# Kernel tuning notes

Measured on AMD Instinct MI355X. Metric: run time of the kernel, lower is better.

The kernel has to match this reference:

```python
"""Two layers of a hybrid autoregressive decoder trunk.

Each layer (pre-RMSNorm before every sub-layer, plain residual adds):
  h += 1/2 * SwiGLU_1(norm(h))                       (macaron half-step FFN)
  h += W_o( sig(g_conv) * ConvBranch + sig(g_attn) * MoBABranch )   (Griffin-style gated merge)
  h += 1/2 * SwiGLU_2(norm(h))                       (macaron half-step FFN)
  h += sigmoid(norm(h) @ W_pg) * (p[i] @ W_pp)       (per-layer input embedding)
final RMSNorm.

Inputs:  x (BATCH, SEQ, D_MODEL) f32, p (DEPTH, BATCH, SEQ, 256) f32,
         positions (BATCH, SEQ) int32, plus stacked per-layer weights.
Output:  (BATCH, SEQ, D_MODEL).
"""
import jax, jax.numpy as jnp
from jax import lax

D_MODEL = 1024
BATCH = 4
SEQ = 4096
DEPTH = 2

PLE_DIM = 256
N_HEADS = 8
HEAD_DIM = 64
ATTN_WIDTH = N_HEADS * HEAD_DIM
CONV_WIDTH = D_MODEL // 2
CONV_K = 3
D_FF = 2816
BLOCK = 256
TOP_K = 3
Q_CHUNK = 64
ROPE_THETA = 10000.0
EPS = 1e-6
IN_COLS = 3 * CONV_WIDTH + 3 * ATTN_WIDTH + 2 * D_MODEL


def rmsnorm(x, g):
    xf = x.astype(jnp.float32)
    y = xf * lax.rsqrt(jnp.mean(xf * xf, axis=-1, keepdims=True) + EPS)
    return (y * g.astype(jnp.float32)).astype(x.dtype)


def swiglu(u, w_gate, w_up, w_down):
    return (jax.nn.silu(u @ w_gate) * (u @ w_up)) @ w_down


def rope(x, positions):
    half = HEAD_DIM // 2
    inv_freq = ROPE_THETA ** (-jnp.arange(half, dtype=jnp.float32) / half)
    ang = positions.astype(jnp.float32)[:, :, None] * inv_freq
    cos = jnp.cos(ang)[:, :, None, :]
    sin = jnp.sin(ang)[:, :, None, :]
    xf = x.astype(jnp.float32)
    x1, x2 = xf[..., :half], xf[..., half:]
    out = jnp.concatenate([x1 * cos - x2 * sin, x2 * cos + x1 * sin], axis=-1)
    return out.astype(x.dtype)


def short_conv_mixer(b_gate, c_gate, xc, conv_w):
    u = c_gate * xc
    s = u.shape[1]
    up = jnp.pad(u, ((0, 0), (CONV_K - 1, 0), (0, 0)))
    conv = up[:, 0:s] * conv_w[0]
    for j in range(1, CONV_K):
        conv = conv + up[:, j:j + s] * conv_w[j]
    return b_gate * conv


def moba_attention(q, k, v):
    b, h, s, dh = q.shape
    nb = max(-(-s // BLOCK), TOP_K)
    pad = nb * BLOCK - s
    kp = jnp.pad(k, ((0, 0), (0, 0), (0, pad), (0, 0)))
    vp = jnp.pad(v, ((0, 0), (0, 0), (0, pad), (0, 0)))
    kb = kp.reshape(b, h, nb, BLOCK, dh)
    vb = vp.reshape(b, h, nb, BLOCK, dh)
    kmean = jnp.mean(kb.astype(jnp.float32), axis=3).astype(k.dtype)
    scale = HEAD_DIM ** -0.5
    bi = jnp.arange(b)[:, None, None, None]
    hi = jnp.arange(h)[None, :, None, None]
    n_chunks = s // Q_CHUNK

    def chunk(c):
        start = c * Q_CHUNK
        blk = start // BLOCK
        qc = lax.dynamic_slice_in_dim(q, start, Q_CHUNK, axis=2)
        gate = jnp.einsum('bhqd,bhnd->bhqn', qc, kmean).astype(jnp.float32)
        gate = jnp.where(jnp.arange(nb) < blk, gate, -jnp.inf)
        _, idx = lax.top_k(gate, TOP_K)
        k_sel = kb[bi, hi, idx]
        v_sel = vb[bi, hi, idx]
        s_sel = jnp.einsum('bhqd,bhqjkd->bhqjk', qc, k_sel).astype(jnp.float32) * scale
        slot_ok = jnp.arange(TOP_K) < blk
        s_sel = jnp.where(slot_ok[:, None], s_sel, -jnp.inf).reshape(b, h, Q_CHUNK, TOP_K * BLOCK)
        k_own = lax.dynamic_slice_in_dim(kp, blk * BLOCK, BLOCK, axis=2)
        v_own = lax.dynamic_slice_in_dim(vp, blk * BLOCK, BLOCK, axis=2)
        s_own = jnp.einsum('bhqd,bhkd->bhqk', qc, k_own).astype(jnp.float32) * scale
        qpos = start + jnp.arange(Q_CHUNK)
        kpos = blk * BLOCK + jnp.arange(BLOCK)
        s_own = jnp.where(kpos[None, :] <= qpos[:, None], s_own, -jnp.inf)
        probs = jax.nn.softmax(jnp.concatenate([s_sel, s_own], axis=-1), axis=-1).astype(v.dtype)
        p_sel = probs[..., :TOP_K * BLOCK].reshape(b, h, Q_CHUNK, TOP_K, BLOCK)
        p_own = probs[..., TOP_K * BLOCK:]
        return (jnp.einsum('bhqjk,bhqjkd->bhqd', p_sel, v_sel)
                + jnp.einsum('bhqk,bhkd->bhqd', p_own, v_own))

    outs = lax.map(chunk, jnp.arange(n_chunks))
    return outs.transpose(1, 2, 0, 3, 4).reshape(b, h, s, dh)


def token_mixing(u, positions, w_in, conv_w, w_conv_out, w_attn_out, w_o):
    b, s, _ = u.shape
    proj = u @ w_in
    cuts = [CONV_WIDTH, 2 * CONV_WIDTH, 3 * CONV_WIDTH,
            3 * CONV_WIDTH + ATTN_WIDTH, 3 * CONV_WIDTH + 2 * ATTN_WIDTH,
            3 * CONV_WIDTH + 3 * ATTN_WIDTH, 3 * CONV_WIDTH + 3 * ATTN_WIDTH + D_MODEL]
    b_gate, c_gate, xc, q, k, v, g_conv, g_attn = jnp.split(proj, cuts, axis=-1)
    y_conv = short_conv_mixer(b_gate, c_gate, xc, conv_w) @ w_conv_out
    q = rope(q.reshape(b, s, N_HEADS, HEAD_DIM), positions).transpose(0, 2, 1, 3)
    k = rope(k.reshape(b, s, N_HEADS, HEAD_DIM), positions).transpose(0, 2, 1, 3)
    v = v.reshape(b, s, N_HEADS, HEAD_DIM).transpose(0, 2, 1, 3)
    o = moba_attention(q, k, v).transpose(0, 2, 1, 3).reshape(b, s, ATTN_WIDTH)
    y_attn = o @ w_attn_out
    merged = jax.nn.sigmoid(g_conv) * y_conv + jax.nn.sigmoid(g_attn) * y_attn
    return merged @ w_o


def _w(key, shape, fan_in):
    return jax.random.normal(key, shape, jnp.float32) * (fan_in ** -0.5)


def _gain(key, shape):
    return 1.0 + 0.02 * jax.random.normal(key, shape, jnp.float32)


def setup_inputs(seed: int = 0) -> dict:
    key = jax.random.key(seed)
    ks = jax.random.split(key, 24)
    offsets = jax.random.randint(ks[2], (BATCH, 1), 0, 1024, dtype=jnp.int32)
    positions = (offsets + jnp.arange(SEQ, dtype=jnp.int32)[None, :]).astype(jnp.int32)
    return {
        "x": jax.random.normal(ks[0], (BATCH, SEQ, D_MODEL), jnp.float32),
        "p": jax.random.normal(ks[1], (DEPTH, BATCH, SEQ, PLE_DIM), jnp.float32),
        "positions": positions,
        "w_in": _w(ks[3], (DEPTH, D_MODEL, IN_COLS), D_MODEL),
        "conv_w": _w(ks[4], (DEPTH, CONV_K, CONV_WIDTH), CONV_K),
        "w_conv_out": _w(ks[5], (DEPTH, CONV_WIDTH, D_MODEL), CONV_WIDTH),
        "w_attn_out": _w(ks[6], (DEPTH, ATTN_WIDTH, D_MODEL), ATTN_WIDTH),
        "w_o": _w(ks[7], (DEPTH, D_MODEL, D_MODEL), D_MODEL),
        "ffn1_gate": _w(ks[8], (DEPTH, D_MODEL, D_FF), D_MODEL),
        "ffn1_up": _w(ks[9], (DEPTH, D_MODEL, D_FF), D_MODEL),
        "ffn1_down": _w(ks[10], (DEPTH, D_FF, D_MODEL), D_FF),
        "ffn2_gate": _w(ks[11], (DEPTH, D_MODEL, D_FF), D_MODEL),
        "ffn2_up": _w(ks[12], (DEPTH, D_MODEL, D_FF), D_MODEL),
        "ffn2_down": _w(ks[13], (DEPTH, D_FF, D_MODEL), D_FF),
        "norm_ffn1": _gain(ks[14], (DEPTH, D_MODEL)),
        "norm_mix": _gain(ks[15], (DEPTH, D_MODEL)),
        "norm_ffn2": _gain(ks[16], (DEPTH, D_MODEL)),
        "norm_ple": _gain(ks[17], (DEPTH, D_MODEL)),
        "w_ple_gate": _w(ks[18], (DEPTH, D_MODEL, D_MODEL), D_MODEL),
        "w_ple_proj": _w(ks[19], (DEPTH, PLE_DIM, D_MODEL), PLE_DIM),
        "norm_final": _gain(ks[20], (D_MODEL,)),
    }


def reference(x, p, positions, w_in, conv_w, w_conv_out, w_attn_out, w_o,
              ffn1_gate, ffn1_up, ffn1_down, ffn2_gate, ffn2_up, ffn2_down,
              norm_ffn1, norm_mix, norm_ffn2, norm_ple, w_ple_gate, w_ple_proj,
              norm_final):
    h = x
    for i in range(DEPTH):
        h = h + 0.5 * swiglu(rmsnorm(h, norm_ffn1[i]), ffn1_gate[i], ffn1_up[i], ffn1_down[i])
        h = h + token_mixing(rmsnorm(h, norm_mix[i]), positions, w_in[i], conv_w[i],
                             w_conv_out[i], w_attn_out[i], w_o[i])
        h = h + 0.5 * swiglu(rmsnorm(h, norm_ffn2[i]), ffn2_gate[i], ffn2_up[i], ffn2_down[i])
        h = h + jax.nn.sigmoid(rmsnorm(h, norm_ple[i]) @ w_ple_gate[i]) * (p[i] @ w_ple_proj[i])
    return rmsnorm(h, norm_final)
```

## Files before the change

kernel.hip:

```cpp
#include <hip/hip_runtime.h>
#include <hip/hip_cooperative_groups.h>
#include <cstdio>
#include <cstdint>

#ifndef MK_ONE_LAUNCH
#define MK_ONE_LAUNCH 1
#endif

#define LAS __attribute__((address_space(3)))
#define GAS __attribute__((address_space(1)))
typedef unsigned short bf16_t;
typedef short bf16x8 __attribute__((ext_vector_type(8)));
typedef float f32x4 __attribute__((ext_vector_type(4)));
typedef float f32x2 __attribute__((ext_vector_type(2)));
typedef unsigned u32x4 __attribute__((ext_vector_type(4)));
typedef unsigned u32x2 __attribute__((ext_vector_type(2)));

constexpr int M = 16384, DM = 1024, FF = 2816, NGU = 2 * FF, NIN = 5120, SEQ = 4096, NBATCH = 4, NHEAD = 8, HD = 64, CW = 512, AW = 512, PLED = 256, DEPTH = 2, NBLK = 16;
constexpr float EPS = 1e-6f;
constexpr float LOG2E = 1.4426950408889634f;
constexpr float C2 = 0.125f * LOG2E;

constexpr size_t MiB = 1u << 20;
constexpr size_t WS_CTL = 0, CTL_ZERO_BYTES = 1 * MiB;
// ... 237 lines not shown
#pragma unroll
            for (int ai = 0; ai < 2; ++ai)
#pragma unroll
                for (int m = 0; m < 4; ++m) { ROWGROUP_BEGIN(r, row0 + ai * HALF + m * 16); const float rs = rstd_at(ssq, r);
#pragma unroll
                    for (int bj = 0; bj < 2; ++bj) { f32x4 v0 = acc[ai][bj][m][0] * rs, v1 = acc[ai][bj][m][1] * rs;
                        if (gate) {
#pragma unroll
                            for (int i = 0; i < 4; ++i) { v0[i] = sigmoidf_(v0[i]); v1[i] = sigmoidf_(v1[i]); } }
                        stg<u32x4>(dst, (unsigned)(r * ldc + colt + bj * HALF + cw) * 2u, pack8(v0, v1)); } }
        }
    }
};

struct EpiMerge {
    static constexpr bool PERM = true, AFTER_DRAIN = false, CARRY = true;
    const bf16_t *SGC, *SGA; bf16_t* MG;
    __device__ __forceinline__ void operator()(AccRef acc, const Unit& u, int wr, int wc, int fr, int fq) const {
        const int row0 = u.pm * BM + wr * 64 + fr, col0 = u.pn * BM + wc * 32 + 8 * fq;
#pragma unroll
        for (int ai = 0; ai < 2; ++ai)
#pragma unroll
            for (int m = 0; m < 4; ++m) { ROWGROUP_BEGIN(r, row0 + ai * HALF + m * 16);
#pragma unroll
                for (int bj = 0; bj < 2; ++bj) { const unsigned off = (unsigned)(r * DM + col0 + bj * HALF) * 2u;
                    f32x4 sa0, sa1; unpack8(ldg<u32x4>(SGA, off), sa0, sa1);
#pragma unroll
                    for (int i = 0; i < 4; ++i) { sa0[i] = fmaxf(sa0[i], 1e-30f); sa1[i] = fmaxf(sa1[i], 1e-30f); }
                    if (u.seg == 0) { f32x4 sc0, sc1; unpack8(ldg<u32x4>(SGC, off), sc0, sc1);
#pragma unroll
                        for (int i = 0; i < 4; ++i) { acc[ai][bj][m][0][i] *= sc0[i] / sa0[i]; acc[ai][bj][m][1][i] *= sc1[i] / sa1[i]; }
                    } else stg<u32x4>(MG, off, pack8(acc[ai][bj][m][0] * sa0, acc[ai][bj][m][1] * sa1)); } }
    }
};

template <int MODE> struct EpiRes {
    static constexpr bool PERM = true, AFTER_DRAIN = true, CARRY = false;
    const float* hin; float* hout; bf16_t* HB; float* ssq_out; float scale; const float* ssq_in; const bf16_t* T2;
    __device__ __forceinline__ void fused(AccRef acc, const Unit& u, int wr, int wc, int fr, int fq, LAS unsigned char* lds, int wid, int lane) const {
        LAS float* P = (LAS float*)lds;
        const int row0 = u.pm * BM + wr * 64 + fr, col0 = u.pn * BM + wc * 32 + 8 * fq;
#pragma unroll
        for (int ai = 0; ai < 2; ++ai)
#pragma unroll
            for (int m = 0; m < 4; ++m) { ROWGROUP_BEGIN(r, row0 + ai * HALF + m * 16); float q = 0.f;
                float rs = 1.f; if (MODE == 1) rs = rstd_at(ssq_in, r);
#pragma unroll
                for (int bj = 0; bj < 2; ++bj) { const unsigned e = (unsigned)(r * DM + col0 + bj * HALF);
                    const f32x4 h0 = ldg<f32x4>(hin, e * 4u), h1 = ldg<f32x4>(hin, e * 4u + 16u);
                    f32x4 y0, y1;
                    if (MODE == 0) { y0 = h0 + acc[ai][bj][m][0] * scale; y1 = h1 + acc[ai][bj][m][1] * scale; }
                    else { f32x4 t0, t1; unpack8(ldg<u32x4>(T2, e * 2u), t0, t1);
#pragma unroll
                        for (int i = 0; i < 4; ++i) { y0[i] = h0[i] + sigmoidf_(acc[ai][bj][m][0][i] * rs) * t0[i]; y1[i] = h1[i] + sigmoidf_(acc[ai][bj][m][1][i] * rs) * t1[i]; } }
                    stg<f32x4>(hout, e * 4u, y0); stg<f32x4>(hout, e * 4u + 16u, y1);
                    stg<u32x4>(HB, e * 2u, pack8(y0, y1));
                    q += (y0[0] * y0[0] + y0[1] * y0[1]) + (y0[2] * y0[2] + y0[3] * y0[3]) + (y1[0] * y1[0] + y1[1] * y1[1]) + (y1[2] * y1[2] + y1[3] * y1[3]); }
                q += shx(q, 16, lane); q += shx(q, 32, lane);
                if (fq == 0) P[(ai * HALF + wr * 64 + m * 16 + fr) * 4 + wc] = q; }
        asm volatile("s_waitcnt lgkmcnt(0)" ::: "memory"); __builtin_amdgcn_s_barrier(); asm volatile("" ::: "memory");
        const int t = wid * 64 + lane;
        if (t < 256) { const f32x4 p = *(const LAS f32x4*)(P + 4 * t); ssq_out[(size_t)(u.pm * BM + t) * 4 + u.pn] = (p.x + p.y) + (p.z + p.w); }
        asm volatile("s_waitcnt lgkmcnt(0)" ::: "memory"); __builtin_amdgcn_s_barrier(); asm volatile("" ::: "memory");
    }
};
}

#include <hip/hip_bf16.h>
#include <cmath>
namespace moba {
using bf16=__hip_bfloat16;
using bf16x8=__attribute__((ext_vector_type(8)))short;
using s16x4=__attribute__((ext_vector_type(4)))short;
using f32x16=__attribute__((ext_vector_type(16)))float;
using u32x4=__attribute__((ext_vector_type(4)))unsigned;
constexpr int BATCH=4,NHEAD=8,SEQ=4096,D=64,DM=NHEAD*D;
constexpr int NW=8,QBLK=32,QB=QBLK*NW,KVBLK=64,NQB=SEQ/QB;
constexpr int ATTN_PITCH=DM, ATTN_UNIT_ROWS=QB;
__device__ __forceinline__ int crow(int r,int hi){return (r&3)+8*(r>>2)+4*hi;}
#define SBAR() __builtin_amdgcn_sched_barrier(0)
__device__ __forceinline__ void cmask(f32x16&p0,f32x16&p1,int jb,int qrel,int hi){
  const float NEG=-INFINITY; int kb=64*jb+4*hi;
  #pragma unroll
  for(int r=0;r<16;++r){int kv=kb+(r&3)+8*(r>>2); if(kv>qrel)p0[r]=NEG; if(kv+32>qrel)p1[r]=NEG;}
}

constexpr int NSLOT=3, SLOTB=8192;
constexpr int LDS_K=0, LDS_V=NSLOT*SLOTB, LDS_WS=2*NSLOT*SLOTB, LDS_OST=LDS_WS+NW*64*4, LDS_KS=LDS_OST+NW*4096, LDS_BYTES=LDS_KS+4096;
constexpr float C2=0.125f*1.4426950408889634f;
__device__ __forceinline__ void glds16(const void*gsrc,unsigned lds_dst){unsigned keep;
  asm volatile("s_mov_b32 %0, m0\n\ts_mov_b32 m0, %2\n\ts_nop 0\n\tglobal_load_lds_dwordx4 %1, off\n\ts_mov_b32 m0, %0":"=&s"(keep):"v"(gsrc),"s"(lds_dst):"memory");}
__device__ __forceinline__ float max3f(float a,float b,float c){float r;asm("v_max3_f32 %0, %1, %2, %3":"=v"(r):"v"(a),"v"(b),"v"(c));return r;}
__device__ __forceinline__ float max2f(float a,float b){float r;asm("v_max_f32_e32 %0, %1, %2":"=v"(r):"v"(a),"v"(b));return r;}
__device__ __forceinline__ float fadd_s(float a,float b){float r;asm("v_add_f32_e32 %0, %1, %2":"=v"(r):"v"(a),"v"(b));return r;}
__device__ __forceinline__ float fsub_s(float a,float b){float r;asm("v_sub_f32_e32 %0, %1, %2":"=v"(r):"v"(a),"v"(b));return r;}
typedef float f32x2_t __attribute__((ext_vector_type(2))); typedef __bf16 bf16x2_t __attribute__((ext_vector_type(2)));
__device__ __forceinline__ unsigned cvtpk_s(float lo,float hi){f32x2_t v={lo,hi};bf16x2_t b=__builtin_convertvector(v,bf16x2_t);return __builtin_bit_cast(unsigned,b);}
#define WAIT_BAR(N) asm volatile("s_waitcnt vmcnt(" #N ") lgkmcnt(0)\n\ts_barrier":::"memory")

__device__ __forceinline__ void qkt(f32x16&p0,f32x16&p1,const char*Kslot,const bf16x8*qr,int r32,int hi){
  const char*kb=Kslot+hi*1024+r32*16;
  #pragma unroll
  for(int d0=0;d0<4;++d0){
    const bf16x8 b0=*reinterpret_cast<const bf16x8*>(kb+d0*2048);
    const bf16x8 b1=*reinterpret_cast<const bf16x8*>(kb+d0*2048+512);
    if(d0==0){p0=__builtin_amdgcn_mfma_f32_32x32x16_bf16(b0,qr[0],f32x16{},0,0,0);p1=__builtin_amdgcn_mfma_f32_32x32x16_bf16(b1,qr[0],f32x16{},0,0,0);}
    else{p0=__builtin_amdgcn_mfma_f32_32x32x16_bf16(b0,qr[d0],p0,0,0,0);p1=__builtin_amdgcn_mfma_f32_32x32x16_bf16(b1,qr[d0],p1,0,0,0);}}
// ... 172 lines not shown
    pw0=(u32x4){PKW(pB0,0),PKW(pB0,2),PKW(pB0,4),PKW(pB0,6)};pw1=(u32x4){PKW(pB0,8),PKW(pB0,10),PKW(pB0,12),PKW(pB0,14)};pw2=(u32x4){PKW(pB1,0),PKW(pB1,2),PKW(pB1,4),PKW(pB1,6)};pw3=(u32x4){PKW(pB1,8),PKW(pB1,10),PKW(pB1,12),PKW(pB1,14)};
    SBAR(); pv(o,vb0+sl_cur,PAF(0),PAF(1),PAF(2),PAF(3)); }
  #undef PKW
  #undef PAF
  #undef VFR
  #undef PIN
  #undef MX3
  #undef GAPA
  #undef GAPB
  #undef EX
  #undef VRD
  #undef KRD
  #undef STEP
  #undef ENDW
  {auto rr=__builtin_amdgcn_permlane32_swap(__float_as_uint(l_reg),__float_as_uint(l_reg),false,false);l_reg=__uint_as_float(rr[0])+__uint_as_float(rr[1]);}
  if(hi==0)wsf[32+r32]=l_reg;asm volatile("s_waitcnt lgkmcnt(0)":::"memory");
  float rli[16];
  #pragma unroll
  for(int r=0;r<16;++r)rli[r]=__builtin_amdgcn_rcpf(wsf[32+crow(r,hi)]);
  bf16*Ow=O+(rowbase+q0+wid*QBLK)*DM+h*D;
  { bf16*stg=(bf16*)(shm+LDS_OST)+wid*2048;
    #pragma unroll
    for(int r=0;r<16;++r){const int orow=crow(r,hi);
      #pragma unroll
      for(int d0=0;d0<2;++d0)stg[orow*64+d0*32+r32]=__float2bfloat16(o[d0][r]*rli[r]);}
    asm volatile("s_waitcnt lgkmcnt(0)":::"memory");
    #pragma unroll
    for(int i=0;i<4;++i){const int row=i*8+(lane>>3),ch=lane&7; const u32x4 v=*(const u32x4*)(stg+row*64+ch*8); ATTN_STORE16(Ow+(long)row*DM+ch*8,v);} }
  asm volatile("s_waitcnt lgkmcnt(0)\n\ts_barrier":::"memory");
  #undef DMA_K
  #undef DMA_V
  #undef KT
  #undef CMASK
  #undef START
  #undef RESC
  #undef ROT
}
constexpr int ATTN_LDS_BYTES=LDS_BYTES;
template<int THRL=8> __device__ __forceinline__ void attn_phase(char*lds,const bf16*Q,const bf16*K,const bf16*V,bf16*O,const float*KSUM,int vcu,int G,int wave_s){
  for(int p=vcu;p<BATCH*NHEAD*8;p+=G){
    #pragma unroll 1
    for(int k=0;k<2;++k){ const int bh=p>>3,s=p&7,qb=k?s:15-s; attn_unit<THRL>(bh>>3,bh&7,qb,Q,K,V,O,KSUM,lds,wave_s); }
  }
}
#undef SBAR
#undef WAIT_BAR
}

__device__ __forceinline__ float wave_sum(float v, int lane) {
#pragma unroll
    for (int o = 1; o < 64; o <<= 1) v += shx(v, o, lane);
    return v;
}
__device__ __forceinline__ void transpose_item(const float* W, int Ksrc, int Nsrc, const float* gain, bf16_t* WT, int k0, int n0, int drow0, LAS float* scr, int lane) {
#pragma unroll 8
    for (int i = 0; i < 32; ++i) { const int kk = 2 * i + (lane >> 5); float v = W[(size_t)(k0 + kk) * Nsrc + n0 + (lane & 31)]; if (gain) v *= gain[k0 + kk]; scr[kk * 33 + (lane & 31)] = v; }
    LDS_WAIT(); asm volatile("" ::: "memory");
    const int c = lane & 7;
#pragma unroll
    for (int j = 0; j < 4; ++j) { const int n = (lane >> 3) + 8 * j; const LAS float* s = scr + (8 * c) * 33 + n;
        u32x4 o; o.x = pk2(s[0 * 33], s[1 * 33]); o.y = pk2(s[2 * 33], s[3 * 33]); o.z = pk2(s[4 * 33], s[5 * 33]); o.w = pk2(s[6 * 33], s[7 * 33]);
        *(u32x4*)(WT + (size_t)(drow0 + n) * Ksrc + k0 + 8 * c) = o; }
    LDS_WAIT(); asm volatile("" ::: "memory");
}
__device__ __forceinline__ int win_drow(int c) {
    if (c < 512) return c;
    if (c < 1024) { const int ch = c - 512; return 512 + (ch >> 7) * 256 + (ch & 127); }
    if (c < 1536) { const int ch = c - 1024; return 512 + (ch >> 7) * 256 + 128 + (ch & 127); }
    if (c < 2560) { const int base = c < 2048 ? 1536 : 2048; const int cq = c - base, head = cq >> 6, half = (cq >> 5) & 1; return base + (head >> 2) * 256 + half * 128 + (head & 3) * 32; }
    return c;
}
__device__ __forceinline__ int gu_drow(int c, int isup) { return (c >> 7) * 256 + isup * 128 + (c & 127); }

struct Args { const float* in[21]; float* out; unsigned char* ws; int ph_lo, ph_hi; };

constexpr int TBL_OFF = MISC_OFF + 128;
__device__ __forceinline__ const float* in_ptr(LAS unsigned char* lds, int k) {
    const LAS unsigned* t = (const LAS unsigned*)(lds + TBL_OFF) + 2 * k; unsigned lo = t[0], hi = t[1];
    lo = __builtin_amdgcn_readfirstlane(lo); hi = __builtin_amdgcn_readfirstlane(hi);
    return (const float*)(GAS const float*)(((unsigned long long)hi << 32) | lo);
}
__device__ __forceinline__ unsigned char* launder(unsigned char* p) { size_t z = 0; asm volatile("" : "+s"(z)); return p + z; }

constexpr int I_GU = 16 * 88, I_D = 44 * 32, I_IN = 16 * 160, I_C = 8 * 32, I_O = 16 * 32, I_PP = 4 * 32;
constexpr int ITEMS_L = 6 * I_GU + I_IN + 2 * I_C + 2 * I_O + I_PP;
static_assert(I_GU == I_D && ITEMS_L == 12672, "item counts");

__device__ __forceinline__ void p0_weights(LAS unsigned char* lds, bf16_t* Wb, LAS float* scr, int gw, int NGW, int lane) {
    for (int gi = gw; gi < 2 * ITEMS_L; gi += NGW) {
        const int L = gi >= ITEMS_L ? 1 : 0; int r = gi - L * ITEMS_L; bf16_t* WL = Wb + (size_t)L * WL_ELEMS;
        if (r < 4 * I_GU) { const int which = r / I_GU; r -= which * I_GU; const int kb = r / 88, nb = r % 88; const int ffn = which >> 1, isup = which & 1;
            const float* src = in_ptr(lds, (ffn ? 11 : 8) + isup) + (size_t)L * DM * FF; const float* gn = in_ptr(lds, ffn ? 16 : 14) + L * DM;
            transpose_item(src, DM, FF, gn, WL + (ffn ? WO_GU2 : WO_GU1), 64 * kb, 32 * nb, gu_drow(32 * nb, isup), scr, lane); continue; }
        r -= 4 * I_GU;
        if (r < 2 * I_D) { const int ffn = r / I_D; r -= ffn * I_D; const int kb = r / 32, nb = r % 32;
            transpose_item(in_ptr(lds, ffn ? 13 : 10) + (size_t)L * FF * DM, FF, DM, nullptr, WL + (ffn ? WO_D2 : WO_D1), 64 * kb, 32 * nb, 32 * nb, scr, lane); continue; }
        r -= 2 * I_D;
        if (r < I_IN) { const int kb = r / 160, nb = r % 160;
            transpose_item(in_ptr(lds, 3) + (size_t)L * DM * NIN, DM, NIN, in_ptr(lds, 15) + L * DM, WL + WO_IN, 64 * kb, 32 * nb, win_drow(32 * nb), scr, lane); continue; }
        r -= I_IN;
        if (r < 2 * I_C) { const int which = r / I_C; r -= which * I_C; const int kb = r / 32, nb = r % 32;
            transpose_item(in_ptr(lds, 5 + which) + (size_t)L * CW * DM, CW, DM, nullptr, WL + (which ? WO_A : WO_C), 64 * kb, 32 * nb, 32 * nb, scr, lane); continue; }
        r -= 2 * I_C;
        if (r < 2 * I_O) { const int which = r / I_O; r -= which * I_O; const int kb = r / 32, nb = r % 32;
            const float* gn = which ? in_ptr(lds, 17) + L * DM : nullptr;
            transpose_item(in_ptr(lds, which ? 18 : 7) + (size_t)L * DM * DM, DM, DM, gn, WL + (which ? WO_PG : WO_O), 64 * kb, 32 * nb, 32 * nb, scr, lane); continue; }
        r -= 2 * I_O;
        { const int kb = r / 32, nb = r % 32;
            transpose_item(in_ptr(lds, 19) + (size_t)L * PLED * DM, PLED, DM, nullptr, WL + WO_PP, 64 * kb, 32 * nb, 32 * nb, scr, lane); }
    }
}
__device__ __forceinline__ void p0_rows(const float* x, const int* pos, bf16_t* HB, float* ssq0, float* rcos, float* rsin, int gw, int NGW, int lane) {
    for (int m = gw; m < M; m += NGW) {
        const f32x4* xr = (const f32x4*)(x + (size_t)m * DM) + lane; f32x4 v[4]; float s = 0.f;
#pragma unroll
        for (int j = 0; j < 4; ++j) { v[j] = xr[64 * j]; s += (v[j].x * v[j].x + v[j].y * v[j].y) + (v[j].z * v[j].z + v[j].w * v[j].w); }
        s = wave_sum(s, lane);
        u32x2* o8 = (u32x2*)(HB + (size_t)m * DM) + lane;
#pragma unroll
        for (int j = 0; j < 4; ++j) { u32x2 w; w.x = pk2(v[j].x, v[j].y); w.y = pk2(v[j].z, v[j].w); o8[64 * j] = w; }
        if (lane == 0) *(f32x4*)(ssq0 + 4 * (size_t)m) = (f32x4){s, 0.f, 0.f, 0.f};
        if (lane < 32) { const float p = (float)pos[m]; const float invf = exp2f(-(float)lane * (13.287712379549449f / 32.0f)); const float ang = p * invf; float sn, cs; sincosf(ang, &sn, &cs);
            rcos[(size_t)m * 32 + lane] = cs; rsin[(size_t)m * 32 + lane] = sn; }
    }
}
__device__ __forceinline__ void pb_convert(const float* p, bf16_t* PB, int gw, int NGW, int lane) {
    for (int m = gw; m < M; m += NGW) { const f32x4 v = *((const f32x4*)(p + (size_t)m * PLED) + lane); u32x2 w; w.x = pk2(v.x, v.y); w.y = pk2(v.z, v.w); *((u32x2*)(PB + (size_t)m * PLED) + lane) = w; }
}
__device__ __forceinline__ void convmix(const bf16_t* BG, const bf16_t* U, const float* cwt, bf16_t* CM, int gt, int NGT) {
    for (int e = gt; e < M * (CW / 8); e += NGT) { const int r = e >> 6, c8 = (e & 63) * 8, s = r & (SEQ - 1);
        const u32x4 b = *(const u32x4*)(BG + (size_t)r * CW + c8), u0 = *(const u32x4*)(U + (size_t)r * CW + c8);
        u32x4 u1 = (u32x4){0u, 0u, 0u, 0u}, u2 = (u32x4){0u, 0u, 0u, 0u};
        if (s >= 1) u1 = *(const u32x4*)(U + (size_t)(r - 1) * CW + c8);
        if (s >= 2) u2 = *(const u32x4*)(U + (size_t)(r - 2) * CW + c8);
        float o[8];
#pragma unroll
        for (int j = 0; j < 4; ++j) { const unsigned bw = b[j], w0 = u0[j], w1 = u1[j], w2 = u2[j]; const int c = c8 + 2 * j;
            o[2 * j] = bf_lo(bw) * (cwt[c] * bf_lo(w2) + cwt[CW + c] * bf_lo(w1) + cwt[2 * CW + c] * bf_lo(w0));
            o[2 * j + 1] = bf_hi(bw) * (cwt[c + 1] * bf_hi(w2) + cwt[CW + c + 1] * bf_hi(w1) + cwt[2 * CW + c + 1] * bf_hi(w0)); }
        u32x4 w; w.x = pk2(o[0], o[1]); w.y = pk2(o[2], o[3]); w.z = pk2(o[4], o[5]); w.w = pk2(o[6], o[7]);
        *(u32x4*)(CM + (size_t)r * CW + c8) = w; }
}
__device__ __forceinline__ void final_norm(float* h, const float* ssq, const float* g, int gw, int NGW, int lane) {
    for (int m = gw; m < M; m += NGW) { const float rs = rstd_of(ssq, m); f32x4* hr = (f32x4*)(h + (size_t)m * DM) + lane; const f32x4* gr = (const f32x4*)g + lane;
#pragma unroll
        for (int j = 0; j < 4; ++j) { const f32x4 v = hr[64 * j], gg = gr[64 * j]; hr[64 * j] = v * rs * gg; } }
}

#define XB_TMO      128
#define XB_XCNT(j)  (256  + 64 * (j))
#define XB_XSUB(j)  (1280 + 64 * (j))
#define XB_XGEN(j)  (2304 + 64 * (j))
#define XB_TOP      3328
#define XB_TOPGEN   3392
#define XCD_BAR_WORDS 3456
#define XB_SPIN_CAP (1u << 22)
constexpr int CW_BAR = 4096;
__device__ __forceinline__ unsigned xb_ld(unsigned* p)              { return __hip_atomic_load(p, __ATOMIC_RELAXED, __HIP_MEMORY_SCOPE_AGENT); }
__device__ __forceinline__ unsigned xb_add(unsigned* p, unsigned v) { return __hip_atomic_fetch_add(p, v, __ATOMIC_RELAXED, __HIP_MEMORY_SCOPE_AGENT); }
__device__ __forceinline__ unsigned xb_xcc_id() { return (unsigned)__builtin_amdgcn_s_getreg((3 << 11) | 20) & 0xFu; }
#define XB_SPIN(cond, bar) do { unsigned _sp = 0; while (cond) { __builtin_amdgcn_s_sleep(1); \
    if ((++_sp & 255u) == 0u) { if (xb_ld(&(bar)[XB_TMO])) break; if (_sp > XB_SPIN_CAP) { atomicAdd(&(bar)[XB_TMO], 1u); break; } } } } while (0)
__device__ __forceinline__ void xcd_barrier_complete(unsigned* bar, unsigned x, unsigned& nloc, unsigned& nx) {
    const unsigned G = gridDim.x * gridDim.y * gridDim.z;
    unsigned sum, cnt, mine, sp = 0u;
    for (;;) {
        sum = 0u; cnt = 0u; mine = 0u;
#pragma unroll
        for (unsigned j = 0; j < 16; ++j) { const unsigned c = xb_ld(&bar[XB_XCNT(j)]); sum += c; cnt += (c > 0u) ? 1u : 0u; mine = (j == x) ? c : mine; }
        if (sum == G) break;
        __builtin_amdgcn_s_sleep(1);
        if ((++sp & 255u) == 0u) { if (xb_ld(&bar[XB_TMO])) break; if (sp > XB_SPIN_CAP) { atomicAdd(&bar[XB_TMO], 1u); break; } }
    }
    nloc = mine > 0u ? mine : 1u; nx = cnt > 0u ? cnt : 1u;
}
__device__ __forceinline__ void xcd_barrier(unsigned* bar, unsigned x, volatile LAS unsigned* st, bool leader_thread) {
    asm volatile("s_waitcnt vmcnt(0)" ::: "memory");
    __syncthreads();
    if (leader_thread) {
        __builtin_amdgcn_s_waitcnt(0);
        unsigned nloc = st[0], nx = st[1];
        if (nloc == 0u) { xcd_barrier_complete(bar, x, nloc, nx); st[0] = nloc; st[1] = nx; }
        const unsigned old = xb_add(&bar[XB_XSUB(x)], 1u);
        const unsigned gen = old / nloc;
        if (old + 1u == (gen + 1u) * nloc) {
            __builtin_amdgcn_fence(__ATOMIC_RELEASE, "agent");
            asm volatile("s_waitcnt vmcnt(0)" ::: "memory");
            const unsigned og = xb_add(&bar[XB_TOP], 1u);
            const unsigned tg = og / nx;
            if (og + 1u == (tg + 1u) * nx) xb_add(&bar[XB_TOPGEN], 1u);
            else XB_SPIN(xb_ld(&bar[XB_TOPGEN]) == tg, bar);
            __builtin_amdgcn_fence(__ATOMIC_ACQUIRE, "agent");
            xb_add(&bar[XB_XGEN(x)], 1u);
            asm volatile("s_waitcnt vmcnt(0)" ::: "memory");
        } else {
            XB_SPIN(xb_ld(&bar[XB_XGEN(x)]) == gen, bar);
            __builtin_amdgcn_fence(__ATOMIC_ACQUIRE, "agent");
            asm volatile("s_waitcnt vmcnt(0)" ::: "memory");
        }
    }
    __syncthreads();
}

constexpr int NPHASE = 20;
#ifndef KMASK
#define KMASK 0x3FF
#endif
#define KIND(j) ((KMASK >> (j)) & 1)
__global__ void __launch_bounds__(NWAVES * 64, 2) skel_fwd(Args args) {
    extern __shared__ __attribute__((aligned(16))) unsigned char lds_raw[];
    LAS unsigned char* lds = (LAS unsigned char*)lds_raw;
    const int wave_s = __builtin_amdgcn_readfirstlane(threadIdx.x >> 6);
    {
        const int t0 = threadIdx.x;
        for (int u = t0; u < (LDS_BYTES - LDSCTL_OFF) / 4; u += NWAVES * 64) ((LAS unsigned*)(lds + LDSCTL_OFF))[u] = 0u;
        __syncthreads();
        if (t0 == 0) { LAS unsigned long long* t = (LAS unsigned long long*)(lds + TBL_OFF);
#pragma unroll
            for (int i = 0; i < 21; ++i) t[i] = (unsigned long long)args.in[i]; }
        __syncthreads();
    }
#if MK_ONE_LAUNCH
    const unsigned xcc = xb_xcc_id();
    if (threadIdx.x == 0) (void)xb_add((unsigned*)(args.ws + WS_CTL) + CW_BAR + XB_XCNT(xcc), 1u);
#endif
    for (int ph = args.ph_lo; ph < args.ph_hi; ++ph) {
        unsigned char* ws = launder(args.ws);
        int bx_ = blockIdx.x, G_ = gridDim.x; asm volatile("" : "+s"(bx_), "+s"(G_));
        const int G = G_, bx = bx_, vcu = (G % 8 == 0) ? (bx % 8) * (G / 8) + bx / 8 : bx, NGW = G * NWAVES;
        const int wave = wave_s, gw = vcu * NWAVES + wave;
#define TID_LANE const int tid = tid_now(wave_s), lane = tid & 63
        const int L = (ph - 1) / 9, j = (ph == 0) ? -1 : (ph == NPHASE - 1) ? 9 : (ph - 1) % 9;
        bf16_t* HB = (bf16_t*)(ws + WS_HB); unsigned char* X = ws + WS_X;
        const bf16_t* WL = (const bf16_t*)(ws + WS_W) + (size_t)L * WL_ELEMS;
        float *ssq0 = (float*)(ws + WS_SSQ0), *ssq1 = (float*)(ws + WS_SSQ1);
        if (KIND(0) && j == -1) { TID_LANE;
            p0_weights(lds, (bf16_t*)(ws + WS_W), (LAS float*)(lds + wave * 16384), gw, NGW, lane);
            p0_rows(in_ptr(lds, 0), (const int*)in_ptr(lds, 2), HB, ssq0, (float*)(ws + WS_COS), (float*)(ws + WS_SIN), gw, NGW, lane);
        } else if (KIND(1) && (j == 0 || j == 6)) {
            pg8::Gemm g{HB, WL + (j ? WO_GU2 : WO_GU1), nullptr, nullptr, DM}; pg8::StaticOrder S; S.init(M, NGU, G, bx);
            pg8::EpiSwiglu E{(bf16_t*)(X + X_ACT), ssq0};
            pg8::gemm_phase<pg8::EpiSwiglu, pg8::StaticOrder, true>(lds, g, S, E, wave_s);
        } else if (KIND(2) && (j == 1 || j == 7)) {
            const float* hin = (ph == 2) ? in_ptr(lds, 0) : args.out;
            { pg8::Gemm g{(const bf16_t*)(X + X_ACT), WL + (j == 7 ? WO_D2 : WO_D1), nullptr, nullptr, FF}; pg8::StaticOrder S; S.init(M, DM, G, bx);
              pg8::EpiRes<0> E{hin, args.out, HB, ssq1, 0.5f, nullptr, nullptr};
              pg8::gemm_phase<pg8::EpiRes<0>, pg8::StaticOrder, false>(lds, g, S, E, wave_s); }
            if (j == 7) { pg8::Gemm g2{(const bf16_t*)(X + X_PB), WL + WO_PP, nullptr, nullptr, PLED}; pg8::StaticOrder S2; S2.init(M, DM, G, bx);
              pg8::EpiPlain E2{(bf16_t*)(X + X_T2), DM};
              pg8::gemm_phase<pg8::EpiPlain, pg8::StaticOrder, true>(lds, g2, S2, E2, wave_s); }
        } else if (KIND(3) && j == 2) {
            pg8::Gemm g{HB, WL + WO_IN, nullptr, nullptr, DM}; pg8::StaticOrder S; S.init(M, NIN, G, bx);
            pg8::EpiWin E{ws, ssq1};
            pg8::gemm_phase<pg8::EpiWin, pg8::StaticOrder, true>(lds, g, S, E, wave_s);
        } else if (KIND(4) && j == 3) { TID_LANE;
            bf16_t* Qb = (bf16_t*)(X + X_Q);
            moba::attn_phase<8>((char*)lds_raw, (const moba::bf16*)Qb, (const moba::bf16*)(X + X_K), (const moba::bf16*)(X + X_V), (moba::bf16*)Qb, (const float*)(ws + WS_KSUM), vcu, G, wave_s);
            convmix((const bf16_t*)(X + X_BG), (const bf16_t*)(X + X_U), in_ptr(lds, 4) + (size_t)L * 3 * CW, HB  , vcu * NWAVES * 64 + tid, NGW * 64);
        } else if (KIND(5) && j == 4) {
            pg8::Gemm g{HB  , WL + WO_C, (const bf16_t*)(X + X_Q)  , WL + WO_A, CW}; pg8::TwoSegOrder S; S.so.init(M, DM, G, bx);
            pg8::EpiMerge E{(const bf16_t*)(X + X_SGC), (const bf16_t*)(X + X_SGA), (bf16_t*)(X + X_MERGED)};
            pg8::gemm_phase<pg8::EpiMerge, pg8::TwoSegOrder, true>(lds, g, S, E, wave_s);
        } else if (KIND(6) && j == 5) {
            { pg8::Gemm g{(const bf16_t*)(X + X_MERGED), WL + WO_O, nullptr, nullptr, DM}; pg8::StaticOrder S; S.init(M, DM, G, bx);
              pg8::EpiRes<0> E{args.out, args.out, HB, ssq0, 1.0f, nullptr, nullptr};
              pg8::gemm_phase<pg8::EpiRes<0>, pg8::StaticOrder, false>(lds, g, S, E, wave_s); }
            TID_LANE; pb_convert(in_ptr(lds, 1) + (size_t)L * M * PLED, (bf16_t*)(X + X_PB), gw, NGW, lane);
        } else if (KIND(7) && j == 8) {
            pg8::Gemm g{HB, WL + WO_PG, nullptr, nullptr, DM}; pg8::StaticOrder S; S.init(M, DM, G, bx);
            pg8::EpiRes<1> E{args.out, args.out, HB, ssq0, 1.0f, ssq1, (const bf16_t*)(X + X_T2)};
            pg8::gemm_phase<pg8::EpiRes<1>, pg8::StaticOrder, false>(lds, g, S, E, wave_s);
        } else if (KIND(8) && j == 9) { TID_LANE;
            final_norm(args.out, ssq0, in_ptr(lds, 20), gw, NGW, lane);
        }
#if MK_ONE_LAUNCH
        if (ph + 1 < args.ph_hi) {
            if (ph == 0) cooperative_groups::this_grid().sync();
            else { const int tb = tid_now(wave_s); xcd_barrier((unsigned*)(args.ws + WS_CTL) + CW_BAR, xcc, (volatile LAS unsigned*)(lds + MISC_OFF) + 8, tb == 0); }
        }
#endif
    }
}

extern "C" void kernel_launch(void* const* d_in, const int* in_sizes, int n_in, void* d_out, int out_size, void* d_ws, size_t ws_size, hipStream_t stream) {
    static int grid = 0;
    if (grid == 0) {
        if (n_in != 21 || in_sizes[0] != M * DM || out_size != M * DM || ws_size < WS_END) { fprintf(stderr, "kernel_launch: unexpected shapes / workspace (%d inputs, ws %zu)\n", n_in, ws_size); grid = -1; return; }
        int dev = 0, cus = 0;
        if (hipGetDevice(&dev) != hipSuccess || hipDeviceGetAttribute(&cus, hipDeviceAttributeMultiprocessorCount, dev) != hipSuccess) { grid = -1; return; }
        if (hipFuncSetAttribute((const void*)skel_fwd, hipFuncAttributeMaxDynamicSharedMemorySize, LDS_BYTES) != hipSuccess) { fprintf(stderr, "kernel_launch: hipFuncSetAttribute failed\n"); grid = -1; return; }
        (void)hipGetLastError();
        grid = 256;
        if (cus != 256) fprintf(stderr, "kernel_launch: device has %d CUs; this kernel is built for 256\n", cus);
    }
    if (grid < 0) return;
    (void)hipMemsetAsync((char*)d_ws + WS_CTL, 0, CTL_ZERO_BYTES, stream);
    Args a{};
    for (int i = 0; i < 21; ++i) a.in[i] = (const float*)d_in[i];
    a.out = (float*)d_out; a.ws = (unsigned char*)d_ws;
#if MK_ONE_LAUNCH
    a.ph_lo = 0; a.ph_hi = NPHASE;
    void* kargs[] = {&a};
    const hipError_t e = hipLaunchCooperativeKernel((const void*)skel_fwd, dim3(grid), dim3(NWAVES * 64), kargs, LDS_BYTES, stream);
    if (e != hipSuccess) fprintf(stderr, "kernel_launch: cooperative launch failed: %s\n", hipGetErrorString(e));
#else
    for (int ph = 0; ph < NPHASE; ++ph) {
        a.ph_lo = ph; a.ph_hi = ph + 1;
        hipLaunchKernelGGL(skel_fwd, dim3(grid), dim3(NWAVES * 64), LDS_BYTES, stream, a);
    }
#endif
}
```

Measured before the change: 2.329 ms.

## Batch weight-transpose loads, overlap PLE projection GEMM, drop initial grid sync

```diff
diff --git a/kernel.hip b/kernel.hip
--- a/kernel.hip
+++ b/kernel.hip
@@ -313,7 +313,7 @@
                     if (MODE == 0) { y0 = h0 + acc[ai][bj][m][0] * scale; y1 = h1 + acc[ai][bj][m][1] * scale; }
                     else { f32x4 t0, t1; unpack8(ldg<u32x4>(T2, e * 2u), t0, t1);
 #pragma unroll
-                        for (int i = 0; i < 4; ++i) { y0[i] = h0[i] + sigmoidf_(acc[ai][bj][m][0][i] * rs) * t0[i]; y1[i] = h1[i] + sigmoidf_(acc[ai][bj][m][1][i] * rs) * t1[i]; } }
+                        for (int i = 0; i < 4; ++i) { y0[i] = h0[i] + scale * sigmoidf_(acc[ai][bj][m][0][i] * rs) * t0[i]; y1[i] = h1[i] + scale * sigmoidf_(acc[ai][bj][m][1][i] * rs) * t1[i]; } }
                     stg<f32x4>(hout, e * 4u, y0); stg<f32x4>(hout, e * 4u + 16u, y1);
                     stg<u32x4>(HB, e * 2u, pack8(y0, y1));
                     q += (y0[0] * y0[0] + y0[1] * y0[1]) + (y0[2] * y0[2] + y0[3] * y0[3]) + (y1[0] * y1[0] + y1[1] * y1[1]) + (y1[2] * y1[2] + y1[3] * y1[3]); }
@@ -592,15 +592,22 @@
     for (int o = 1; o < 64; o <<= 1) v += shx(v, o, lane);
     return v;
 }
-__device__ __forceinline__ void transpose_item(const float* W, int Ksrc, int Nsrc, const float* gain, bf16_t* WT, int k0, int n0, int drow0, LAS float* scr, int lane) {
-#pragma unroll 8
-    for (int i = 0; i < 32; ++i) { const int kk = 2 * i + (lane >> 5); float v = W[(size_t)(k0 + kk) * Nsrc + n0 + (lane & 31)]; if (gain) v *= gain[k0 + kk]; scr[kk * 33 + (lane & 31)] = v; }
+struct TItem { const float* W; const float* gain; bf16_t* WT; int Ksrc, Nsrc, k0, n0, drow0; };
+__device__ __forceinline__ void titem_load(const TItem& d, f32x4 (&v)[8], float (&g)[8], int lane) {
+    const int r8 = lane >> 3, c4 = (lane & 7) * 4;
+#pragma unroll
+    for (int i = 0; i < 8; ++i) { const int kk = 8 * i + r8; v[i] = *(const f32x4*)(d.W + (size_t)(d.k0 + kk) * d.Nsrc + d.n0 + c4); g[i] = d.gain ? d.gain[d.k0 + kk] : 1.0f; }
+}
+__device__ __forceinline__ void titem_finish(const TItem& d, const f32x4 (&v)[8], const float (&g)[8], LAS float* scr, int lane) {
+    const int r8 = lane >> 3, c4 = (lane & 7) * 4;
+#pragma unroll
+    for (int i = 0; i < 8; ++i) { const int kk = 8 * i + r8; LAS float* p = scr + kk * 33 + c4; p[0] = v[i].x * g[i]; p[1] = v[i].y * g[i]; p[2] = v[i].z * g[i]; p[3] = v[i].w * g[i]; }
     LDS_WAIT(); asm volatile("" ::: "memory");
     const int c = lane & 7;
 #pragma unroll
     for (int j = 0; j < 4; ++j) { const int n = (lane >> 3) + 8 * j; const LAS float* s = scr + (8 * c) * 33 + n;
-        u32x4 o; o.x = pk2(s[0 * 33], s[1 * 33]); o.y = pk2(s[2 * 33], s[3 * 33]); o.z = pk2(s[4 * 33], s[5 * 33]); o.w = pk2(s[6 * 33], s[7 * 33]);
-        *(u32x4*)(WT + (size_t)(drow0 + n) * Ksrc + k0 + 8 * c) = o; }
+        u32x4 o; o.x = cvt_pk_bf16(s[0 * 33], s[1 * 33]); o.y = cvt_pk_bf16(s[2 * 33], s[3 * 33]); o.z = cvt_pk_bf16(s[4 * 33], s[5 * 33]); o.w = cvt_pk_bf16(s[6 * 33], s[7 * 33]);
+        *(u32x4*)(d.WT + (size_t)(d.drow0 + n) * d.Ksrc + d.k0 + 8 * c) = o; }
     LDS_WAIT(); asm volatile("" ::: "memory");
 }
 __device__ __forceinline__ int win_drow(int c) {
@@ -626,42 +633,54 @@
 constexpr int ITEMS_L = 6 * I_GU + I_IN + 2 * I_C + 2 * I_O + I_PP;
 static_assert(I_GU == I_D && ITEMS_L == 12672, "item counts");
 
+__device__ __forceinline__ TItem p0_decode(LAS unsigned char* lds, bf16_t* Wb, int gi) {
+    TItem d; const int L = gi >= ITEMS_L ? 1 : 0; int r = gi - L * ITEMS_L; bf16_t* WL = Wb + (size_t)L * WL_ELEMS; d.gain = nullptr;
+    if (r < 4 * I_GU) { const int which = r / I_GU; r -= which * I_GU; const int kb = r / 88, nb = r % 88; const int ffn = which >> 1, isup = which & 1;
+        d.W = in_ptr(lds, (ffn ? 11 : 8) + isup) + (size_t)L * DM * FF; d.gain = in_ptr(lds, ffn ? 16 : 14) + L * DM; d.WT = WL + (ffn ? WO_GU2 : WO_GU1);
+        d.Ksrc = DM; d.Nsrc = FF; d.k0 = 64 * kb; d.n0 = 32 * nb; d.drow0 = gu_drow(32 * nb, isup); return d; }
+    r -= 4 * I_GU;
+    if (r < 2 * I_D) { const int ffn = r / I_D; r -= ffn * I_D; const int kb = r / 32, nb = r % 32;
+        d.W = in_ptr(lds, ffn ? 13 : 10) + (size_t)L * FF * DM; d.WT = WL + (ffn ? WO_D2 : WO_D1); d.Ksrc = FF; d.Nsrc = DM; d.k0 = 64 * kb; d.n0 = 32 * nb; d.drow0 = 32 * nb; return d; }
+    r -= 2 * I_D;
+    if (r < I_IN) { const int kb = r / 160, nb = r % 160;
+        d.W = in_ptr(lds, 3) + (size_t)L * DM * NIN; d.gain = in_ptr(lds, 15) + L * DM; d.WT = WL + WO_IN; d.Ksrc = DM; d.Nsrc = NIN; d.k0 = 64 * kb; d.n0 = 32 * nb; d.drow0 = win_drow(32 * nb); return d; }
+    r -= I_IN;
+    if (r < 2 * I_C) { const int which = r / I_C; r -= which * I_C; const int kb = r / 32, nb = r % 32;
+        d.W = in_ptr(lds, 5 + which) + (size_t)L * CW * DM; d.WT = WL + (which ? WO_A : WO_C); d.Ksrc = CW; d.Nsrc = DM; d.k0 = 64 * kb; d.n0 = 32 * nb; d.drow0 = 32 * nb; return d; }
+    r -= 2 * I_C;
+    if (r < 2 * I_O) { const int which = r / I_O; r -= which * I_O; const int kb = r / 32, nb = r % 32;
+        d.W = in_ptr(lds, which ? 18 : 7) + (size_t)L * DM * DM; if (which) d.gain = in_ptr(lds, 17) + L * DM; d.WT = WL + (which ? WO_PG : WO_O); d.Ksrc = DM; d.Nsrc = DM; d.k0 = 64 * kb; d.n0 = 32 * nb; d.drow0 = 32 * nb; return d; }
+    r -= 2 * I_O;
+    { const int kb = r / 32, nb = r % 32;
+        d.W = in_ptr(lds, 19) + (size_t)L * PLED * DM; d.WT = WL + WO_PP; d.Ksrc = PLED; d.Nsrc = DM; d.k0 = 64 * kb; d.n0 = 32 * nb; d.drow0 = 32 * nb; return d; }
+}
 __device__ __forceinline__ void p0_weights(LAS unsigned char* lds, bf16_t* Wb, LAS float* scr, int gw, int NGW, int lane) {
-    for (int gi = gw; gi < 2 * ITEMS_L; gi += NGW) {
-        const int L = gi >= ITEMS_L ? 1 : 0; int r = gi - L * ITEMS_L; bf16_t* WL = Wb + (size_t)L * WL_ELEMS;
-        if (r < 4 * I_GU) { const int which = r / I_GU; r -= which * I_GU; const int kb = r / 88, nb = r % 88; const int ffn = which >> 1, isup = which & 1;
-            const float* src = in_ptr(lds, (ffn ? 11 : 8) + isup) + (size_t)L * DM * FF; const float* gn = in_ptr(lds, ffn ? 16 : 14) + L * DM;
-            transpose_item(src, DM, FF, gn, WL + (ffn ? WO_GU2 : WO_GU1), 64 * kb, 32 * nb, gu_drow(32 * nb, isup), scr, lane); continue; }
-        r -= 4 * I_GU;
-        if (r < 2 * I_D) { const int ffn = r / I_D; r -= ffn * I_D; const int kb = r / 32, nb = r % 32;
-            transpose_item(in_ptr(lds, ffn ? 13 : 10) + (size_t)L * FF * DM, FF, DM, nullptr, WL + (ffn ? WO_D2 : WO_D1), 64 * kb, 32 * nb, 32 * nb, scr, lane); continue; }
-        r -= 2 * I_D;
-        if (r < I_IN) { const int kb = r / 160, nb = r % 160;
-            transpose_item(in_ptr(lds, 3) + (size_t)L * DM * NIN, DM, NIN, in_ptr(lds, 15) + L * DM, WL + WO_IN, 64 * kb, 32 * nb, win_drow(32 * nb), scr, lane); continue; }
-        r -= I_IN;
-        if (r < 2 * I_C) { const int which = r / I_C; r -= which * I_C; const int kb = r / 32, nb = r % 32;
-            transpose_item(in_ptr(lds, 5 + which) + (size_t)L * CW * DM, CW, DM, nullptr, WL + (which ? WO_A : WO_C), 64 * kb, 32 * nb, 32 * nb, scr, lane); continue; }
-        r -= 2 * I_C;
-        if (r < 2 * I_O) { const int which = r / I_O; r -= which * I_O; const int kb = r / 32, nb = r % 32;
-            const float* gn = which ? in_ptr(lds, 17) + L * DM : nullptr;
-            transpose_item(in_ptr(lds, which ? 18 : 7) + (size_t)L * DM * DM, DM, DM, gn, WL + (which ? WO_PG : WO_O), 64 * kb, 32 * nb, 32 * nb, scr, lane); continue; }
-        r -= 2 * I_O;
-        { const int kb = r / 32, nb = r % 32;
-            transpose_item(in_ptr(lds, 19) + (size_t)L * PLED * DM, PLED, DM, nullptr, WL + WO_PP, 64 * kb, 32 * nb, 32 * nb, scr, lane); }
+    for (int gi = gw; gi < 2 * ITEMS_L; gi += 2 * NGW) {
+        const bool two = gi + NGW < 2 * ITEMS_L;
+        const TItem d0 = p0_decode(lds, Wb, gi), d1 = p0_decode(lds, Wb, two ? gi + NGW : gi);
+        f32x4 v0[8], v1[8]; float g0[8], g1[8];
+        titem_load(d0, v0, g0, lane); if (two) titem_load(d1, v1, g1, lane);
+        titem_finish(d0, v0, g0, scr, lane); if (two) titem_finish(d1, v1, g1, scr, lane);
     }
 }
 __device__ __forceinline__ void p0_rows(const float* x, const int* pos, bf16_t* HB, float* ssq0, float* rcos, float* rsin, int gw, int NGW, int lane) {
-    for (int m = gw; m < M; m += NGW) {
-        const f32x4* xr = (const f32x4*)(x + (size_t)m * DM) + lane; f32x4 v[4]; float s = 0.f;
-#pragma unroll
-        for (int j = 0; j < 4; ++j) { v[j] = xr[64 * j]; s += (v[j].x * v[j].x + v[j].y * v[j].y) + (v[j].z * v[j].z + v[j].w * v[j].w); }
-        s = wave_sum(s, lane);
-        u32x2* o8 = (u32x2*)(HB + (size_t)m * DM) + lane;
-#pragma unroll
-        for (int j = 0; j < 4; ++j) { u32x2 w; w.x = pk2(v[j].x, v[j].y); w.y = pk2(v[j].z, v[j].w); o8[64 * j] = w; }
-        if (lane == 0) *(f32x4*)(ssq0 + 4 * (size_t)m) = (f32x4){s, 0.f, 0.f, 0.f};
-        if (lane < 32) { const float p = (float)pos[m]; const float invf = exp2f(-(float)lane * (13.287712379549449f / 32.0f)); const float ang = p * invf; float sn, cs; sincosf(ang, &sn, &cs);
-            rcos[(size_t)m * 32 + lane] = cs; rsin[(size_t)m * 32 + lane] = sn; }
+    for (int m0 = gw; m0 < M; m0 += 2 * NGW) {
+        f32x4 v[2][4];
+#pragma unroll
+        for (int u = 0; u < 2; ++u) { const int m = (m0 + u * NGW < M) ? m0 + u * NGW : m0; const f32x4* xr = (const f32x4*)(x + (size_t)m * DM) + lane;
+#pragma unroll
+            for (int j = 0; j < 4; ++j) v[u][j] = xr[64 * j]; }
+#pragma unroll
+        for (int u = 0; u < 2; ++u) { const int m = m0 + u * NGW; if (m < M) { float s = 0.f;
+#pragma unroll
+            for (int j = 0; j < 4; ++j) s += (v[u][j].x * v[u][j].x + v[u][j].y * v[u][j].y) + (v[u][j].z * v[u][j].z + v[u][j].w * v[u][j].w);
+            s = wave_sum(s, lane);
+            u32x2* o8 = (u32x2*)(HB + (size_t)m * DM) + lane;
+#pragma unroll
+            for (int j = 0; j < 4; ++j) { u32x2 w; w.x = cvt_pk_bf16(v[u][j].x, v[u][j].y); w.y = cvt_pk_bf16(v[u][j].z, v[u][j].w); o8[64 * j] = w; }
+            if (lane == 0) *(f32x4*)(ssq0 + 4 * (size_t)m) = (f32x4){s, 0.f, 0.f, 0.f};
+            if (lane < 32) { const float p = (float)pos[m]; const float invf = exp2f(-(float)lane * (13.287712379549449f / 32.0f)); const float ang = p * invf; float sn, cs; sincosf(ang, &sn, &cs);
+                rcos[(size_t)m * 32 + lane] = cs; rsin[(size_t)m * 32 + lane] = sn; } } }
     }
 }
 __device__ __forceinline__ void pb_convert(const float* p, bf16_t* PB, int gw, int NGW, int lane) {
@@ -742,6 +761,15 @@
     __syncthreads();
 }
 
+#ifndef REP_J
+#define REP_J 99
+#endif
+#ifndef REP_N
+#define REP_N 0
+#endif
+#ifndef REP_BAR
+#define REP_BAR 0
+#endif
 constexpr int NPHASE = 20;
 #ifndef KMASK
 #define KMASK 0x3FF
@@ -764,7 +792,7 @@
     const unsigned xcc = xb_xcc_id();
     if (threadIdx.x == 0) (void)xb_add((unsigned*)(args.ws + WS_CTL) + CW_BAR + XB_XCNT(xcc), 1u);
 #endif
-    for (int ph = args.ph_lo; ph < args.ph_hi; ++ph) {
+    for (int ph = args.ph_lo, rep_left = REP_N; ph < args.ph_hi; ) {
         unsigned char* ws = launder(args.ws);
         int bx_ = blockIdx.x, G_ = gridDim.x; asm volatile("" : "+s"(bx_), "+s"(G_));
         const int G = G_, bx = bx_, vcu = (G % 8 == 0) ? (bx % 8) * (G / 8) + bx / 8 : bx, NGW = G * NWAVES;
@@ -774,6 +802,7 @@
         bf16_t* HB = (bf16_t*)(ws + WS_HB); unsigned char* X = ws + WS_X;
         const bf16_t* WL = (const bf16_t*)(ws + WS_W) + (size_t)L * WL_ELEMS;
         float *ssq0 = (float*)(ws + WS_SSQ0), *ssq1 = (float*)(ws + WS_SSQ1);
+        const bool dummy = (REP_N > 0) && (j == REP_J) && (rep_left > 0);
         if (KIND(0) && j == -1) { TID_LANE;
             p0_weights(lds, (bf16_t*)(ws + WS_W), (LAS float*)(lds + wave * 16384), gw, NGW, lane);
             p0_rows(in_ptr(lds, 0), (const int*)in_ptr(lds, 2), HB, ssq0, (float*)(ws + WS_COS), (float*)(ws + WS_SIN), gw, NGW, lane);
@@ -781,12 +810,16 @@
             pg8::Gemm g{HB, WL + (j ? WO_GU2 : WO_GU1), nullptr, nullptr, DM}; pg8::StaticOrder S; S.init(M, NGU, G, bx);
             pg8::EpiSwiglu E{(bf16_t*)(X + X_ACT), ssq0};
             pg8::gemm_phase<pg8::EpiSwiglu, pg8::StaticOrder, true>(lds, g, S, E, wave_s);
+            if (j == 6 && G == 256 && bx >= 128) {
+                pg8::Gemm g2{(const bf16_t*)(X + X_PB), WL + WO_PP, nullptr, nullptr, PLED}; pg8::StaticOrder S2; S2.init(M, DM, 128, bx - 128);
+                pg8::EpiPlain E2{(bf16_t*)(X + X_T2), DM};
+                pg8::gemm_phase<pg8::EpiPlain, pg8::StaticOrder, true>(lds, g2, S2, E2, wave_s); }
         } else if (KIND(2) && (j == 1 || j == 7)) {
             const float* hin = (ph == 2) ? in_ptr(lds, 0) : args.out;
             { pg8::Gemm g{(const bf16_t*)(X + X_ACT), WL + (j == 7 ? WO_D2 : WO_D1), nullptr, nullptr, FF}; pg8::StaticOrder S; S.init(M, DM, G, bx);
-              pg8::EpiRes<0> E{hin, args.out, HB, ssq1, 0.5f, nullptr, nullptr};
+              pg8::EpiRes<0> E{hin, args.out, HB, ssq1, dummy ? 0.0f : 0.5f, nullptr, nullptr};
               pg8::gemm_phase<pg8::EpiRes<0>, pg8::StaticOrder, false>(lds, g, S, E, wave_s); }
-            if (j == 7) { pg8::Gemm g2{(const bf16_t*)(X + X_PB), WL + WO_PP, nullptr, nullptr, PLED}; pg8::StaticOrder S2; S2.init(M, DM, G, bx);
+            if (j == 7 && G != 256) { pg8::Gemm g2{(const bf16_t*)(X + X_PB), WL + WO_PP, nullptr, nullptr, PLED}; pg8::StaticOrder S2; S2.init(M, DM, G, bx);
               pg8::EpiPlain E2{(bf16_t*)(X + X_T2), DM};
               pg8::gemm_phase<pg8::EpiPlain, pg8::StaticOrder, true>(lds, g2, S2, E2, wave_s); }
         } else if (KIND(3) && j == 2) {
@@ -795,7 +828,7 @@
             pg8::gemm_phase<pg8::EpiWin, pg8::StaticOrder, true>(lds, g, S, E, wave_s);
         } else if (KIND(4) && j == 3) { TID_LANE;
             bf16_t* Qb = (bf16_t*)(X + X_Q);
-            moba::attn_phase<8>((char*)lds_raw, (const moba::bf16*)Qb, (const moba::bf16*)(X + X_K), (const moba::bf16*)(X + X_V), (moba::bf16*)Qb, (const float*)(ws + WS_KSUM), vcu, G, wave_s);
+            moba::attn_phase<8>((char*)lds_raw, (const moba::bf16*)Qb, (const moba::bf16*)(X + X_K), (const moba::bf16*)(X + X_V), (moba::bf16*)(dummy ? HB + (size_t)M * 512 : Qb), (const float*)(ws + WS_KSUM), vcu, G, wave_s);
             convmix((const bf16_t*)(X + X_BG), (const bf16_t*)(X + X_U), in_ptr(lds, 4) + (size_t)L * 3 * CW, HB  , vcu * NWAVES * 64 + tid, NGW * 64);
         } else if (KIND(5) && j == 4) {
             pg8::Gemm g{HB  , WL + WO_C, (const bf16_t*)(X + X_Q)  , WL + WO_A, CW}; pg8::TwoSegOrder S; S.so.init(M, DM, G, bx);
@@ -803,22 +836,23 @@
             pg8::gemm_phase<pg8::EpiMerge, pg8::TwoSegOrder, true>(lds, g, S, E, wave_s);
         } else if (KIND(6) && j == 5) {
             { pg8::Gemm g{(const bf16_t*)(X + X_MERGED), WL + WO_O, nullptr, nullptr, DM}; pg8::StaticOrder S; S.init(M, DM, G, bx);
-              pg8::EpiRes<0> E{args.out, args.out, HB, ssq0, 1.0f, nullptr, nullptr};
+              pg8::EpiRes<0> E{args.out, args.out, HB, ssq0, dummy ? 0.0f : 1.0f, nullptr, nullptr};
               pg8::gemm_phase<pg8::EpiRes<0>, pg8::StaticOrder, false>(lds, g, S, E, wave_s); }
             TID_LANE; pb_convert(in_ptr(lds, 1) + (size_t)L * M * PLED, (bf16_t*)(X + X_PB), gw, NGW, lane);
         } else if (KIND(7) && j == 8) {
             pg8::Gemm g{HB, WL + WO_PG, nullptr, nullptr, DM}; pg8::StaticOrder S; S.init(M, DM, G, bx);
-            pg8::EpiRes<1> E{args.out, args.out, HB, ssq0, 1.0f, ssq1, (const bf16_t*)(X + X_T2)};
+            pg8::EpiRes<1> E{args.out, args.out, HB, ssq0, dummy ? 0.0f : 1.0f, ssq1, (const bf16_t*)(X + X_T2)};
             pg8::gemm_phase<pg8::EpiRes<1>, pg8::StaticOrder, false>(lds, g, S, E, wave_s);
         } else if (KIND(8) && j == 9) { TID_LANE;
             final_norm(args.out, ssq0, in_ptr(lds, 20), gw, NGW, lane);
         }
 #if MK_ONE_LAUNCH
         if (ph + 1 < args.ph_hi) {
-            if (ph == 0) cooperative_groups::this_grid().sync();
-            else { const int tb = tid_now(wave_s); xcd_barrier((unsigned*)(args.ws + WS_CTL) + CW_BAR, xcc, (volatile LAS unsigned*)(lds + MISC_OFF) + 8, tb == 0); }
+            if (args.ph_lo < 0) cooperative_groups::this_grid().sync();
+            { for (int rb = 0; rb <= REP_BAR; ++rb) { const int tb = tid_now(wave_s); xcd_barrier((unsigned*)(args.ws + WS_CTL) + CW_BAR, xcc, (volatile LAS unsigned*)(lds + MISC_OFF) + 8, tb == 0); } }
         }
 #endif
+        if (dummy) --rep_left; else { ++ph; rep_left = REP_N; }
     }
 }
 
```

After: 2.171 ms. -6.8%, faster.
